# Optimization experiments

Measured on AMD Instinct MI355X. Metric: run time of the kernel, lower is better.

Reference implementation:

```python
import jax
import jax.numpy as jnp
from jax import lax

D_MODEL = 1024
BATCH = 8
SEQ = 4096
DEPTH = 2

GRID_W = 64
CTX_LEN = 256
NORM_EPS = 1e-6
N_MOD = 6

POOL_WINDOWS = (2, 4, 8, 16)
POOL_WIDTH = D_MODEL // 4
POOL_GROUP = POOL_WIDTH // len(POOL_WINDOWS)

MLA_HEADS = 8
MLA_NOPE = 64
MLA_ROPE = 32
MLA_V = 64
MLA_Q_RANK = 384
MLA_KV_RANK = 256
MLA_WIDTH = MLA_HEADS * MLA_V
Q_BLOCK = 128
ROPE_BASE = 10000.0

RWKV_HEAD = 64
RWKV_WIDTH = D_MODEL // 4
RWKV_HEADS = RWKV_WIDTH // RWKV_HEAD
DECAY_RANK = 64
AAA_RANK = 64
GATE_RANK = 128
RWKV_GN_EPS = 64e-5
RWKV_SIZES = (RWKV_WIDTH, RWKV_WIDTH, RWKV_WIDTH, DECAY_RANK, DECAY_RANK, AAA_RANK, AAA_RANK, GATE_RANK)
RWKV_IN = 3 * RWKV_WIDTH + 2 * DECAY_RANK + 2 * AAA_RANK + GATE_RANK

N_BRANCH = 3
IN_SIZES = (POOL_WIDTH, MLA_Q_RANK, MLA_KV_RANK, MLA_ROPE, RWKV_IN, N_BRANCH * D_MODEL)
IN_COLS = POOL_WIDTH + MLA_Q_RANK + MLA_KV_RANK + MLA_ROPE + RWKV_IN + N_BRANCH * D_MODEL
D_FF = 4 * D_MODEL


def split_cols(z, sizes):
    idx = []
    acc = 0
    for s in sizes[:-1]:
        acc += s
        idx.append(acc)
    return jnp.split(z, idx, axis=-1)


def rms_norm(x, g, eps=NORM_EPS):
    xf = x.astype(jnp.float32)
    y = xf * lax.rsqrt(jnp.mean(xf * xf, axis=-1, keepdims=True) + eps)
    return (y * g).astype(x.dtype)


def modulate(h, shift, scale):
    return h * (1.0 + scale) + shift


def axial_rope_tables(n_tokens):
    rows = n_tokens // GRID_W
    row = jnp.repeat(jnp.arange(rows), GRID_W).astype(jnp.float32)
    col = jnp.tile(jnp.arange(GRID_W), rows).astype(jnp.float32)
    n_freq = MLA_ROPE // 4
    inv_freq = jnp.power(ROPE_BASE, -jnp.arange(n_freq, dtype=jnp.float32) / n_freq)
    ang = jnp.concatenate([row[:, None] * inv_freq, col[:, None] * inv_freq], axis=-1)
    return jnp.cos(ang), jnp.sin(ang)


def apply_rope(x, cos, sin):
    half = MLA_ROPE // 2
    cos = cos.astype(x.dtype)
    sin = sin.astype(x.dtype)
    x1, x2 = x[..., :half], x[..., half:]
    return jnp.concatenate([x1 * cos - x2 * sin, x1 * sin + x2 * cos], axis=-1)


def pool_mixer(u, pool_w, pool_scale):
    B, L, _ = u.shape
    uf = u.astype(jnp.float32)
    csum = jnp.concatenate([jnp.zeros((B, 1, POOL_WIDTH), jnp.float32), jnp.cumsum(uf, axis=1)], axis=1)
    t = jnp.arange(L)
    groups = []
    for gi, win in enumerate(POOL_WINDOWS):
        sl = slice(gi * POOL_GROUP, (gi + 1) * POOL_GROUP)
        lo = jnp.clip(t - win // 2, 0, L)
        hi = jnp.clip(t + win // 2, 0, L)
        total = jnp.take(csum[..., sl], hi, axis=1) - jnp.take(csum[..., sl], lo, axis=1)
        mean = total / (hi - lo).astype(jnp.float32)[:, None]
        groups.append(mean - uf[..., sl])
    pooled = jnp.stack(groups, axis=2).astype(u.dtype)
    y = jnp.einsum('blgc,gcd->blgd', pooled, pool_w).reshape(B, L, POOL_WIDTH)
    return y * pool_scale


def mla_queries(q_c, p):
    B, L, _ = q_c.shape
    q = (rms_norm(q_c, p['mla_q_norm']) @ p['mla_w_uq']).reshape(B, L, MLA_HEADS, MLA_NOPE + MLA_ROPE)
    q_nope = rms_norm(q[..., :MLA_NOPE], p['qk_gain_q'][:MLA_NOPE])
    q_rope = rms_norm(q[..., MLA_NOPE:], p['qk_gain_q'][MLA_NOPE:])
    return q_nope, q_rope


def mla_keys(kv_c, k_r, p):
    B, L, _ = kv_c.shape
    kv = (rms_norm(kv_c, p['mla_kv_norm']) @ p['mla_w_ukv']).reshape(B, L, MLA_HEADS, MLA_NOPE + MLA_V)
    k_nope = rms_norm(kv[..., :MLA_NOPE], p['qk_gain_k'][:MLA_NOPE])
    v = kv[..., MLA_NOPE:]
    k_rope = rms_norm(k_r, p['qk_gain_k'][MLA_NOPE:])
    return k_nope, k_rope, v


def attend(qn, qr, kn, kr, v):
    s = jnp.einsum('bqhd,bkhd->bhqk', qn, kn) + jnp.einsum('bqhd,bkd->bhqk', qr, kr)
    s = s.astype(jnp.float32) * ((MLA_NOPE + MLA_ROPE) ** -0.5)
    prob = jax.nn.softmax(s, axis=-1)
    return jnp.einsum('bhqk,bkhd->bqhd', prob.astype(v.dtype), v)


def latent_attention(qn, qr, kn, kr, v):
    B, L, H, _ = qn.shape
    nb = L // Q_BLOCK

    def blocks(a):
        return jnp.moveaxis(a.reshape((B, nb, Q_BLOCK) + a.shape[2:]), 1, 0)

    out = lax.map(lambda q: attend(q[0], q[1], kn, kr, v), (blocks(qn), blocks(qr)))
    return jnp.moveaxis(out, 0, 1).reshape(B, L, H * MLA_V)


def bidir_shift(z, mu_prev, mu_next):
    zp = jnp.pad(z, ((0, 0), (1, 0), (0, 0)))[:, :-1]
    zn = jnp.pad(z, ((0, 0), (0, 1), (0, 0)))[:, 1:]
    return z + mu_prev * (zp - z) + mu_next * (zn - z)


def rwkv_prepare(z, p):
    B, L, _ = z.shape
    z = bidir_shift(z.astype(jnp.float32), p['rwkv_mu'][0], p['rwkv_mu'][1])
    r, k, v, wd_f, wd_b, ad_f, ad_b, gd = split_cols(z, RWKV_SIZES)

    def heads(t):
        return t.reshape(B, L, RWKV_HEADS, RWKV_HEAD).astype(jnp.float32)

    kk = heads(k * p['rwkv_kk'])
    kk = kk * lax.rsqrt(jnp.maximum(jnp.sum(kk * kk, axis=-1, keepdims=True), 1e-24))
    dirs = []
    for d, (wd, ad) in enumerate(((wd_f, ad_f), (wd_b, ad_b))):
        w_log = -jax.nn.softplus(-(p['rwkv_w0'][d] + jnp.tanh(wd) @ p['rwkv_w2'][d])) - 0.5
        decay = jnp.exp(-jnp.exp(w_log.astype(jnp.float32)))
        a = jax.nn.sigmoid(p['rwkv_a0'][d] + ad @ p['rwkv_a2'][d])
        k_d = k * (1.0 + (a - 1.0) * p['rwkv_ka'][d])
        a_h = heads(a)
        dirs.append((heads(decay), heads(k_d), -kk, kk * a_h))
    return heads(r), heads(v), gd, dirs


def rwkv7_scan(s0, r, decay, k, a_vec, b_vec, v, reverse, emit):
    def step(S, inp):
        r_t, w_t, k_t, a_t, b_t, v_t = inp
        sa = jnp.einsum('bhvk,bhk->bhv', S, a_t)
        S = S * w_t[:, :, None, :] + sa[..., None] * b_t[:, :, None, :] + v_t[..., None] * k_t[:, :, None, :]
        y = jnp.einsum('bhvk,bhk->bhv', S, r_t) if emit else None
        return S, y

    xs = tuple(jnp.moveaxis(t, 1, 0) for t in (r, decay, k, a_vec, b_vec, v))
    S, ys = lax.scan(step, s0, xs, reverse=reverse)
    return S, (jnp.moveaxis(ys, 0, 1) if emit else None)


def rwkv_readout(y, r, v, k_f, k_b, gd, p):
    B, L = y.shape[:2]
    mu = jnp.mean(y, axis=-1, keepdims=True)
    var = jnp.mean(jnp.square(y - mu), axis=-1, keepdims=True)
    yn = ((y - mu) * lax.rsqrt(var + RWKV_GN_EPS)).reshape(B, L, RWKV_WIDTH) * p['rwkv_ln_w'] + p['rwkv_ln_b']
    bonus = jnp.sum(r * (0.5 * (k_f + k_b)) * p['rwkv_rk'], axis=-1, keepdims=True) * v
    g = jax.nn.sigmoid(gd) @ p['rwkv_g2']
    return (yn + bonus.reshape(B, L, RWKV_WIDTH)) * g


def merge_branches(o_pool, o_mla, o_rwkv, gate_cols, p):
    g_pool, g_mla, g_rwkv = jnp.split(jax.nn.sigmoid(gate_cols), N_BRANCH, axis=-1)
    m = (g_pool * (o_pool @ p['w_br_pool'])
         + g_mla * (o_mla @ p['w_br_mla'])
         + g_rwkv * (o_rwkv @ p['w_br_rwkv']))
    return m @ p['w_o']


def mixer_sublayer(h_l, h_c, p, cos, sin, need_ctx):
    B, L, _ = h_l.shape
    Lc = h_c.shape[1]
    pool_l, qc_l, kvc_l, kr_l, rw_l, gate_l = split_cols(h_l @ p['w_in'], IN_SIZES)
    pool_c, qc_c, kvc_c, kr_c, rw_c, gate_c = split_cols(h_c @ p['w_in'], IN_SIZES)

    o_pool_l = pool_mixer(pool_l, p['pool_w'], p['pool_scale'])

    kn_c, krn_c, v_c = mla_keys(kvc_c, kr_c, p)
    kn_l, krn_l, v_l = mla_keys(kvc_l, kr_l, p)
    krn_l = apply_rope(krn_l, cos, sin)
    qn_l, qr_l = mla_queries(qc_l, p)
    qr_l = apply_rope(qr_l, cos[:, None, :], sin[:, None, :])
    o_mla_l = latent_attention(qn_l, qr_l,
                               jnp.concatenate([kn_l, kn_c], axis=1),
                               jnp.concatenate([krn_l, krn_c], axis=1),
                               jnp.concatenate([v_l, v_c], axis=1))

    r_c, vr_c, gd_c, dirs_c = rwkv_prepare(rw_c, p)
    r_l, vr_l, gd_l, dirs_l = rwkv_prepare(rw_l, p)
    s0 = jnp.zeros((B, RWKV_HEADS, RWKV_HEAD, RWKV_HEAD), jnp.float32)
    ys_l = []
    ys_c = []
    for d in range(2):
        rev = d == 1
        s_ctx, yc = rwkv7_scan(s0, r_c, *dirs_c[d], vr_c, rev, need_ctx)
        _, yl = rwkv7_scan(s_ctx, r_l, *dirs_l[d], vr_l, rev, True)
        ys_l.append(yl)
        ys_c.append(yc)
    o_rwkv_l = rwkv_readout(ys_l[0] + ys_l[1], r_l, vr_l, dirs_l[0][1], dirs_l[1][1], gd_l, p)

    out_l = merge_branches(o_pool_l, o_mla_l, o_rwkv_l, gate_l, p)
    if not need_ctx:
        return out_l, None

    o_pool_c = pool_mixer(pool_c, p['pool_w'], p['pool_scale'])
    qn_c, qr_c = mla_queries(qc_c, p)
    o_mla_c = attend(qn_c, qr_c, kn_c, krn_c, v_c).reshape(B, Lc, MLA_WIDTH)
    o_rwkv_c = rwkv_readout(ys_c[0] + ys_c[1], r_c, vr_c, dirs_c[0][1], dirs_c[1][1], gd_c, p)
    out_c = merge_branches(o_pool_c, o_mla_c, o_rwkv_c, gate_c, p)
    return out_l, out_c


def sq_relu_mlp(h, w1, w2):
    return jnp.square(jax.nn.relu(h @ w1)) @ w2


def setup_inputs(seed: int = 0) -> dict:
    key = jax.random.key(seed)
    keys = iter(jax.random.split(key, 48))

    def nrm(shape, scale):
        return scale * jax.random.normal(next(keys), shape, jnp.float32)

    D = D_MODEL
    return {
        'x': nrm((BATCH, SEQ, D), 1.0),
        'c': nrm((BATCH, D), 1.0),
# ... rest of the reference not shown
```

## Files before the change

kernel.hip:

```cpp
#include <hip/hip_runtime.h>
#include <hip/hip_cooperative_groups.h>
#include <stdint.h>
#include <cstdio>
namespace cg = cooperative_groups;

typedef unsigned short u16;
typedef __attribute__((ext_vector_type(8))) short bf16x8;
typedef __attribute__((ext_vector_type(4))) float f32x4;
typedef __attribute__((ext_vector_type(16))) float f32x16;
typedef __bf16 bf16x2_t __attribute__((ext_vector_type(2)));
typedef float float2_t __attribute__((ext_vector_type(2)));

#define DI __device__ __forceinline__

constexpr int D = 1024, NB = 8, L = 4096, LC = 256, LK = 4352;
constexpr int NTL = NB * L;
constexpr int NTC = NB * LC;
constexpr int NT = NTL + NTC;
constexpr int INC = 5152;
constexpr int ZA = 928;
constexpr int ZR = 1152;
constexpr int DFF = 4096;

constexpr size_t al256(size_t x) { return (x + 255) / 256 * 256; }
// ... 357 lines not shown
  for (int i = 0; i < 4; ++i) {
    const int c = tid + i * 256, row = c >> 3, kc = (c & 7) * 8;
    *(uint4*)(As + row * LDT + kc) = ra[i];
    if (i < NBI) *(uint4*)(Bs + row * LDT + kc) = rb[i];
  }
  __syncthreads();
  const int nk = K >> 6;
  for (int kt = 0; kt < nk; ++kt) {
    const int cur = kt & 1;
    if (kt + 1 < nk) {
      const int k0 = (kt + 1) * 64;
#pragma unroll
      for (int i = 0; i < 4; ++i) ra[i] = la.load(i, m0, k0);
#pragma unroll
      for (int i = 0; i < NBI; ++i) {
        const int c = tid + i * 256, row = c >> 3, kc = (c & 7) * 8;
        rb[i] = *(const uint4*)(Bt + (size_t)(n0 + row) * ldb + k0 + kc);
      }
    }
    const u16* Ac = As + cur * 128 * LDT + (wr * 64 + lr) * LDT + lq * 8;
    const u16* Bc = Bs + cur * 128 * LDT + (wc * 16 * NI + lr) * LDT + lq * 8;
#pragma unroll
    for (int ks = 0; ks < 2; ++ks) {
      bf16x8 af[4], bfr[NI];
#pragma unroll
      for (int mi = 0; mi < 4; ++mi) af[mi] = *(const bf16x8*)(Ac + mi * 16 * LDT + ks * 32);
#pragma unroll
      for (int ni = 0; ni < NI; ++ni) bfr[ni] = *(const bf16x8*)(Bc + ni * 16 * LDT + ks * 32);
#pragma unroll
      for (int mi = 0; mi < 4; ++mi)
#pragma unroll
        for (int ni = 0; ni < NI; ++ni)
          acc[mi][ni] = __builtin_amdgcn_mfma_f32_16x16x32_bf16(bfr[ni], af[mi], acc[mi][ni], 0, 0, 0);
    }
    if (kt + 1 < nk) {
      const int nxt = cur ^ 1;
#pragma unroll
      for (int i = 0; i < 4; ++i) {
        const int c = tid + i * 256, row = c >> 3, kc = (c & 7) * 8;
        *(uint4*)(As + nxt * 128 * LDT + row * LDT + kc) = ra[i];
        if (i < NBI) *(uint4*)(Bs + nxt * 128 * LDT + row * LDT + kc) = rb[i];
      }
    }
    __syncthreads();
  }
}
template <int NI>
DI void zero_acc(f32x4 (&acc)[4][NI]) {
#pragma unroll
  for (int i = 0; i < 4; ++i)
#pragma unroll
    for (int j = 0; j < NI; ++j) acc[i][j] = f32x4{0.f, 0.f, 0.f, 0.f};
}
template <int NI, bool BATCH = false>
DI void gemm256(f32x4 (&acc)[8][NI], const u16* __restrict__ A, int lda, const u16* __restrict__ Bt, int ldb, int K, int m0, int n0, char* smem) {
  LAUNDER_IDS
  const int lane = tid__ & 63, wave = tid__ >> 6, wr = wave >> 1, wc = wave & 1, lr = lane & 15, lq = lane >> 4;
  constexpr int NBW = NI / 2;
  constexpr int STAGE = 16384 + NI * 2 * 1024;
  constexpr int LPS = 4 + NBW;
  const int srow = lane >> 2, scol = ((lane & 3) ^ ((lane >> 5) << 1)) * 8;
  const u16* Ag = A + (size_t)(m0 + wave * 64 + srow) * lda + scol;
  const u16* Bg = Bt + (size_t)(n0 + wave * NBW * 16 + srow) * ldb + scol;
  char* la = smem + (wave * 4) * 1024 + lane * 16;
  char* lb = smem + 16384 + (wave * NBW) * 1024 + lane * 16;
#define G256_ISSUE(S, K0) do { \
    _Pragma("unroll") for (int j_ = 0; j_ < 4; ++j_) \
      __builtin_amdgcn_global_load_lds((const unsigned*)(Ag + (size_t)j_ * 16 * lda + (K0)), (__attribute__((address_space(3))) unsigned*)(la + (S) * STAGE + j_ * 1024), 16, 0, 0); \
    _Pragma("unroll") for (int j_ = 0; j_ < NBW; ++j_) \
      __builtin_amdgcn_global_load_lds((const unsigned*)(Bg + (size_t)j_ * 16 * ldb + (K0)), (__attribute__((address_space(3))) unsigned*)(lb + (S) * STAGE + j_ * 1024), 16, 0, 0); \
  } while (0)
  const int nk = K >> 5;
  G256_ISSUE(0, 0);
  if (nk > 1) G256_ISSUE(1, 32);
  const int foff = lr * 64 + ((lq ^ ((lr >> 3) << 1)) * 16);
  int st = 0;
  for (int kt = 0; kt < nk; ++kt) {
    if (kt + 1 < nk) asm volatile("s_waitcnt vmcnt(%0) lgkmcnt(0)" :: "n"(LPS) : "memory");
    else asm volatile("s_waitcnt vmcnt(0) lgkmcnt(0)" ::: "memory");
    __builtin_amdgcn_s_barrier();
    if (kt + 2 < nk) { const int s2 = st >= 1 ? st - 1 : 2; G256_ISSUE(s2, (kt + 2) * 32); }
    const char* sb = smem + st * STAGE + foff;
    bf16x8 af[8], bfr[NI];
#pragma unroll
    for (int mi = 0; mi < 8; ++mi) af[mi] = *(const bf16x8*)(sb + (wr * 8 + mi) * 1024);
#pragma unroll
    for (int ni = 0; ni < NI; ++ni) bfr[ni] = *(const bf16x8*)(sb + 16384 + (wc * NI + ni) * 1024);
#pragma unroll
    for (int mi = 0; mi < 8; ++mi)
#pragma unroll
      for (int ni = 0; ni < NI; ++ni)
        acc[mi][ni] = __builtin_amdgcn_mfma_f32_16x16x32_bf16(bfr[ni], af[mi], acc[mi][ni], 0, 0, 0);
    st = st == 2 ? 0 : st + 1;
  }
  asm volatile("s_waitcnt lgkmcnt(0)" ::: "memory");
  __builtin_amdgcn_s_barrier();
#undef G256_ISSUE
}
template <int NI>
DI void zero_acc8(f32x4 (&acc)[8][NI]) {
#pragma unroll
  for (int i = 0; i < 8; ++i)
#pragma unroll
    for (int j = 0; j < NI; ++j) acc[i][j] = f32x4{0.f, 0.f, 0.f, 0.f};
}
#define EPI_BEGIN const int lr1_ = launder_v(lr), lq1_ = launder_v(lq), wr1_ = launder_v(wr), wc1_ = launder_v(wc); { const int lr = lr1_, lq = lq1_, wr = wr1_, wc = wc1_; (void)lr; (void)lq; (void)wr; (void)wc;
#define EPI_END }
#define WAVE_COORDS const int lane = tid__ & 63, wave = tid__ >> 6, wr = wave >> 1, wc = wave & 1, lr = lane & 15, lq = lane >> 4; (void)wr; (void)wc; (void)lr; (void)lq;

DI void phase_zgemm(const Params& p, int l, char* smem) {
  LAUNDER_IDS
  WAVE_COORDS
  const u16* Wt = (const u16*)(p.ws + OFF_W + (size_t)l * W_LAYER + WO_WIN);
  const u16* hb = (const u16*)(p.ws + OFF_HB1);
  u16* za = (u16*)(p.ws + OFF_R2); u16* zr = (u16*)(p.ws + OFF_R1);
  for (int it = 0;; ++it) {
    int tm, tn;
    if (!tile_map(it, NT / 256, 17, blk__, gridDim.x, tm, tn)) break;
    const int m0 = tm * 256, n0 = tn * 128;
    f32x4 acc[8][4]; zero_acc8<4>(acc);
    gemm256<4, false>(acc, hb, 1024, Wt, 1024, 1024, m0, n0, smem);
    EPI_BEGIN
#pragma unroll
    for (int mi = 0; mi < 8; ++mi) {
      const int m = m0 + wr * 128 + mi * 16 + lr;
#pragma unroll
      for (int ni = 0; ni < 4; ++ni) {
        const int n = n0 + wc * 64 + ni * 16 + lq * 4;
        uint2 v; v.x = pack2(acc[mi][ni][0], acc[mi][ni][1]); v.y = pack2(acc[mi][ni][2], acc[mi][ni][3]);
        if (n < ZA) *(uint2*)(za + (size_t)m * ZA + n) = v;
        else if (n < ZA + ZR) *(uint2*)(zr + (size_t)m * ZR + (n - ZA)) = v;
      }
    }
    EPI_END
  }
}

DI void phase_tokA(const Params& p, int l) {
  LAUNDER_IDS
  const int wave = tid__ >> 6, lane = tid__ & 63;
  const u16* za = (const u16*)(p.ws + OFF_R2);
  float* rsq = (float*)(p.ws + OFF_RSQ); float* rskv = (float*)(p.ws + OFF_RSKV);
  u16* krb = (u16*)(p.ws + OFF_KR);
  u16* pooled = (u16*)(p.ws + OFF_R4);
  const float* rt = (const float*)(p.ws + OFF_ROPE);
  const float* gk = p.in[I_GK] + l * 96;
  for (int r = blk__ * 4 + wave; r < NT; r += gridDim.x * 4) {
    const u16* z = za + (size_t)r * ZA;
    const bool lat = r < NTL;
    const int b = lat ? r >> 12 : (r - NTL) >> 8;
    const int t = lat ? r & 4095 : (r - NTL) & 255;
    const int Ls = lat ? L : LC;
    const int pos = lat ? t : 4096 + t;
    float sq = 0.f, skv = 0.f;
#pragma unroll
    for (int i = 0; i < 6; ++i) { const float v = bf2f(z[256 + i * 64 + lane]); sq += v * v; }
#pragma unroll
    for (int i = 0; i < 4; ++i) { const float v = bf2f(z[640 + i * 64 + lane]); skv += v * v; }
    sq = wavesum(sq); skv = wavesum(skv);
    if (lane == 0) { rsq[r] = rsqrtf(sq * (1.f / 384.f) + 1e-6f); rskv[r] = rsqrtf(skv * (1.f / 256.f) + 1e-6f); }
    {
      const int d = lane & 31;
      float kr = bf2f(z[896 + d]);
      float ss = rowsum16(kr * kr);
      { const int si = __builtin_bit_cast(int, ss);
        ss = __builtin_bit_cast(float, __builtin_amdgcn_readlane(si, 0)) + __builtin_bit_cast(float, __builtin_amdgcn_readlane(si, 16)); }
      kr = kr * rsqrtf(ss * (1.f / 32.f) + 1e-6f) * gk[64 + d];
      const float other = __shfl_xor(kr, 16, 64);
      float outv = kr;
      if (lat) {
        const int i = d & 15;
        const int pp = i < 8 ? (t >> 6) : (t & 63);
        const float cs = rt[(pp * 8 + (i & 7)) * 2], sn = rt[(pp * 8 + (i & 7)) * 2 + 1];
        outv = d < 16 ? kr * cs - other * sn : other * sn + kr * cs;
// ... 40 lines not shown
  }
  const float* mu0 = PV; const float* mu1 = PV + ZR; const float* kkw = PV + 2 * ZR;
  const float* w0p = kkw + 256; const float* a0p = w0p + 512; const float* kap = a0p + 512;
  for (int tile = blk__; tile < NT / 16; tile += gridDim.x) {
    const int r0 = tile * 16;
    const bool lat = r0 < NTL;
    const int t0 = lat ? r0 & 4095 : (r0 - NTL) & 255;
    const int Ls = lat ? L : LC;
    __syncthreads();
    {
      uint4 v[11];
#pragma unroll
      for (int i = 0; i < 11; ++i) {
        const int c = tid + i * 256;
        const int ri = c / 144, ch = c - ri * 144;
        const int tt = t0 - 1 + ri;
        const int cc = min(c, 18 * 144 - 1);
        const int rc = cc / 144, chc = cc - rc * 144;
        const int ttc = min(max(t0 - 1 + rc, 0), Ls - 1);
        const uint4 ld = *(const uint4*)(zr + (size_t)(r0 - t0 + ttc) * ZR + chc * 8);
        const bool ok = (c < 18 * 144) && (tt >= 0) && (tt < Ls);
        v[i] = ok ? ld : make_uint4(0, 0, 0, 0);
      }
#pragma unroll
      for (int i = 0; i < 11; ++i) {
        const int c = tid + i * 256;
        const int ri = c / 144, ch = c - ri * 144;
        if (c < 18 * 144) {
          *(uint2*)(Zs + ri * ZSL + ch * 8) = make_uint2(v[i].x, v[i].y);
          *(uint2*)(Zs + ri * ZSL + ch * 8 + 4) = make_uint2(v[i].z, v[i].w);
        }
      }
    }
    __syncthreads();
#pragma unroll 4
    for (int e = tid; e < 16 * 384; e += 256) {
      const int i = e / 384, c = e - i * 384, zc = 768 + c;
      const float z = bf2f(Zs[(i + 1) * ZSL + zc]), zp = bf2f(Zs[i * ZSL + zc]), zn = bf2f(Zs[(i + 2) * ZSL + zc]);
      float v = z + mu0[zc] * (zp - z) + mu1[zc] * (zn - z);
      if (c < 128) v = 1.f - 2.f / (1.f + __expf(2.f * v)); else if (c >= 256) v = sigmoidf_(v);
      TA[i * TAL + c] = f2bf(v);
    }
    __syncthreads();
    const int row = r0 + lr;
    auto shifted4 = [&](int zc, float (&out)[4]) {
      const uint2 c0 = *(const uint2*)(Zs + (lr + 1) * ZSL + zc), cp = *(const uint2*)(Zs + lr * ZSL + zc), cn = *(const uint2*)(Zs + (lr + 2) * ZSL + zc);
      const float4 m0 = *(const float4*)(mu0 + zc), m1 = *(const float4*)(mu1 + zc);
      float z, zp, zn;
      z = bflo(c0.x); zp = bflo(cp.x); zn = bflo(cn.x); out[0] = z + m0.x * (zp - z) + m1.x * (zn - z);
      z = bfhi(c0.x); zp = bfhi(cp.x); zn = bfhi(cn.x); out[1] = z + m0.y * (zp - z) + m1.y * (zn - z);
      z = bflo(c0.y); zp = bflo(cp.y); zn = bflo(cn.y); out[2] = z + m0.z * (zp - z) + m1.z * (zn - z);
      z = bfhi(c0.y); zp = bfhi(cp.y); zn = bfhi(cn.y); out[3] = z + m0.w * (zp - z) + m1.w * (zn - z);
    };
    auto product = [&](f32x4 (&ac)[4], const u16* W, int Kq, int off) {
#pragma unroll
      for (int ni = 0; ni < 4; ++ni) ac[ni] = f32x4{0.f, 0.f, 0.f, 0.f};
#pragma unroll 2
      for (int ks = 0; ks < Kq / 32; ++ks) {
        const bf16x8 bop = *(const bf16x8*)(TA + lr * TAL + off + ks * 32 + lq * 8);
#pragma unroll
        for (int ni = 0; ni < 4; ++ni) {
          const bf16x8 aop = *(const bf16x8*)(W + (size_t)(wave * 64 + ni * 16 + lr) * Kq + ks * 32 + lq * 8);
          ac[ni] = __builtin_amdgcn_mfma_f32_16x16x32_bf16(aop, bop, ac[ni], 0, 0, 0);
        }
      }
      __builtin_amdgcn_sched_barrier(0);
    };
    float ss = 0.f;
#pragma unroll
    for (int ni = 0; ni < 4; ++ni) {
      const int ch = wave * 64 + ni * 16 + lq * 4;
      float kx[4]; shifted4(256 + ch, kx);
      const float4 kw = *(const float4*)(kkw + ch);
      const float a0 = kx[0] * kw.x, a1 = kx[1] * kw.y, a2 = kx[2] * kw.z, a3 = kx[3] * kw.w;
      ss += a0 * a0 + a1 * a1 + a2 * a2 + a3 * a3;
    }
    ss += __shfl_xor(ss, 16, 64); ss += __shfl_xor(ss, 32, 64);
    const float kinv = rsqrtf(fmaxf(ss, 1e-24f));
    {
      f32x4 ag[4];
      product(ag, (const u16*)(wl + WO_RG2), 128, 256);
#pragma unroll
      for (int ni = 0; ni < 4; ++ni) {
        const int ch = wave * 64 + ni * 16 + lq * 4;
        const size_t o = (size_t)row * 256 + ch;
        float rx[4], kx[4], vx[4];
        shifted4(ch, rx); shifted4(256 + ch, kx); shifted4(512 + ch, vx);
        const float4 kw = *(const float4*)(kkw + ch);
        *(uint2*)(sc + SA_R * (size_t)NT * 256 + o) = make_uint2(pack2(rx[0], rx[1]), pack2(rx[2], rx[3]));
        *(uint2*)(sc + SA_V * (size_t)NT * 256 + o) = make_uint2(pack2(vx[0], vx[1]), pack2(vx[2], vx[3]));
        *(uint2*)(sc + SA_KKN * (size_t)NT * 256 + o) = make_uint2(pack2(-kx[0] * kw.x * kinv, -kx[1] * kw.y * kinv), pack2(-kx[2] * kw.z * kinv, -kx[3] * kw.w * kinv));
        *(uint2*)(sc + SA_G * (size_t)NT * 256 + o) = make_uint2(pack2(ag[ni][0], ag[ni][1]), pack2(ag[ni][2], ag[ni][3]));
        __builtin_amdgcn_sched_barrier(0);
      }
    }
#pragma unroll 1
    for (int d = 0; d < 2; ++d) {
      f32x4 aw[4], aa[4];
      product(aw, (const u16*)(wl + WO_RW2) + (size_t)d * 256 * 64, 64, d * 64);
      product(aa, (const u16*)(wl + WO_RA2) + (size_t)d * 256 * 64, 64, 128 + d * 64);
      __builtin_amdgcn_sched_barrier(0);
      u16* oOMW = sc + (d ? SA_OMWB : SA_OMWF) * (size_t)NT * 256;
      u16* oKD = sc + (d ? SA_KDB : SA_KDF) * (size_t)NT * 256;
      u16* oB = sc + (d ? SA_BB : SA_BF) * (size_t)NT * 256;
#pragma unroll
      for (int ni = 0; ni < 4; ++ni) {
        const int ch = wave * 64 + ni * 16 + lq * 4;
        const size_t o = (size_t)row * 256 + ch;
        float kx[4]; shifted4(256 + ch, kx);
        const float4 kw = *(const float4*)(kkw + ch);
        const float kkn[4] = {kx[0] * kw.x * kinv, kx[1] * kw.y * kinv, kx[2] * kw.z * kinv, kx[3] * kw.w * kinv};
        const float4 w0 = *(const float4*)(w0p + d * 256 + ch);
        const float4 a0 = *(const float4*)(a0p + d * 256 + ch);
        const float4 ka = *(const float4*)(kap + d * 256 + ch);
        const float w0a[4] = {w0.x, w0.y, w0.z, w0.w}, a0a[4] = {a0.x, a0.y, a0.z, a0.w}, kaa[4] = {ka.x, ka.y, ka.z, ka.w};
        float omw[4], kd[4], bb[4];
#pragma unroll
        for (int j = 0; j < 4; ++j) {
          const float xw = -(w0a[j] + aw[ni][j]);
          const float sp = fmaxf(xw, 0.f) + __logf(1.f + __expf(-fabsf(xw)));
          const float wlog = -sp - 0.5f;
          const float e = __expf(wlog);
          omw[j] = 1.f - __expf(-e);
          const float a = sigmoidf_(a0a[j] + aa[ni][j]);
          kd[j] = kx[j] * (1.f + (a - 1.f) * kaa[j]);
          bb[j] = kkn[j] * a;
        }
        *(uint2*)(oOMW + o) = make_uint2(pack2(omw[0], omw[1]), pack2(omw[2], omw[3]));
        *(uint2*)(oKD + o) = make_uint2(pack2(kd[0], kd[1]), pack2(kd[2], kd[3]));
        *(uint2*)(oB + o) = make_uint2(pack2(bb[0], bb[1]), pack2(bb[2], bb[3]));
        __builtin_amdgcn_sched_barrier(0);
      }
    }
  }
}

DI size_t qk_index(int m, int h) {
  const bool lat = m < NTL;
  const int b = lat ? m >> 12 : (m - NTL) >> 8;
  const int pos = lat ? m & 4095 : 4096 + ((m - NTL) & 255);
  return ((size_t)(b * 8 + h) * LK + pos) * 96;
}
DI void phase_qkv(const Params& p, int l, char* smem) {
  LAUNDER_IDS
  WAVE_COORDS
  const char* wl = p.ws + OFF_W + (size_t)l * W_LAYER;
  const u16* za = (const u16*)(p.ws + OFF_R2);
  const float* rsq0 = (const float*)(p.ws + OFF_RSQ); const float* rskv0 = (const float*)(p.ws + OFF_RSKV);
  u16* Qb = (u16*)(p.ws + OFF_R1); u16* Kb = (u16*)(p.ws + OFF_R1 + SZ_Q); u16* Vt = (u16*)(p.ws + OFF_R1 + 2 * SZ_Q);
  const float* rt0 = (const float*)(p.ws + OFF_ROPE);
  const float* gq0 = p.in[I_GQ] + l * 96; const float* gk0 = p.in[I_GK] + l * 96;
  const float QS = 0.10206207261596577f * 1.4426950408889634f;
  constexpr int NTM = NT / 256;
  for (int it = 0;; ++it) {
    int tm, tn;
    if (!tile_map(it, NTM, 6, blk__, gridDim.x, tm, tn)) break;
    f32x4 acc[8][4]; zero_acc8<4>(acc);
    {
      const int m0 = tm * 256, n0 = tn * 128;
      gemm256<4>(acc, za + 256, ZA, (const u16*)(wl + WO_UQ), 384, 384, m0, n0, smem);
      EPI_BEGIN
      const float* gq = gq0; const float* rt = rt0; const float* rsq = rsq0;
      asm volatile("" : "+v"(gq), "+v"(rt), "+v"(rsq));
      const int nw = n0 + wc * 64;
#pragma unroll
      for (int mi = 0; mi < 8; ++mi) {
        __builtin_amdgcn_sched_barrier(0);
        const int m = m0 + wr * 128 + mi * 16 + lr;
        const float rs = rsq[m];
        if (nw < 512) {
          const int h = nw >> 6;
          float ss = 0.f;
#pragma unroll
          for (int ni = 0; ni < 4; ++ni)
#pragma unroll
            for (int j = 0; j < 4; ++j) { const float v = acc[mi][ni][j] * rs; ss += v * v; }
          ss += __shfl_xor(ss, 16, 64); ss += __shfl_xor(ss, 32, 64);
          const float f = rs * rsqrtf(ss * (1.f / 64.f) + 1e-6f) * QS;
          u16* dst = Qb + qk_index(m, h);
#pragma unroll
          for (int ni = 0; ni < 4; ++ni) {
            const int d = ni * 16 + lq * 4;
            const float4 g = *(const float4*)(gq + d);
            *(uint2*)(dst + d) = make_uint2(pack2(acc[mi][ni][0] * f * g.x, acc[mi][ni][1] * f * g.y), pack2(acc[mi][ni][2] * f * g.z, acc[mi][ni][3] * f * g.w));
          }
        } else {
          const bool lat = m < NTL;
          const int tt = m & 4095;
#pragma unroll
          for (int hh = 0; hh < 2; ++hh) {
            __builtin_amdgcn_sched_barrier(0);
            const int h = ((nw - 512) >> 5) + hh;
            float ss = 0.f;
#pragma unroll
            for (int ni = 0; ni < 2; ++ni)
#pragma unroll
              for (int j = 0; j < 4; ++j) { const float v = acc[mi][hh * 2 + ni][j] * rs; ss += v * v; }
            ss += __shfl_xor(ss, 16, 64); ss += __shfl_xor(ss, 32, 64);
            const float f = rs * rsqrtf(ss * (1.f / 32.f) + 1e-6f) * QS;
            const int i0 = lq * 4;
            const float4 g1 = *(const float4*)(gq + 64 + i0), g2 = *(const float4*)(gq + 80 + i0);
            const float g1a[4] = {g1.x, g1.y, g1.z, g1.w}, g2a[4] = {g2.x, g2.y, g2.z, g2.w};
            float o1[4], o2[4];
#pragma unroll
            for (int j = 0; j < 4; ++j) {
              const float x1 = acc[mi][hh * 2][j] * f * g1a[j], x2 = acc[mi][hh * 2 + 1][j] * f * g2a[j];
              float cs = 1.f, sn = 0.f;
              if (lat) {
                const int i = i0 + j;
                const int pp = i < 8 ? (tt >> 6) : (tt & 63);
                cs = rt[(pp * 8 + (i & 7)) * 2]; sn = rt[(pp * 8 + (i & 7)) * 2 + 1];
              }
              o1[j] = x1 * cs - x2 * sn; o2[j] = x1 * sn + x2 * cs;
            }
            u16* dst = Qb + qk_index(m, h) + 64;
            *(uint2*)(dst + i0) = make_uint2(pack2(o1[0], o1[1]), pack2(o1[2], o1[3]));
            *(uint2*)(dst + 16 + i0) = make_uint2(pack2(o2[0], o2[1]), pack2(o2[2], o2[3]));
          }
        }
      }
      EPI_END
    }
  }
  __builtin_amdgcn_sched_barrier(0);
  for (int it = 0;; ++it) {
    int tm, tn;
    if (!tile_map(it, NTM, 8, blk__, gridDim.x, tm, tn)) break;
    f32x4 acc[8][4]; zero_acc8<4>(acc);
    {
      const int h = tn, m0 = tm * 256, n0 = h * 128;
      gemm256<4>(acc, za + 640, ZA, (const u16*)(wl + WO_UKV), 256, 256, m0, n0, smem);
      EPI_BEGIN
      const float* gk = gk0; const float* rskv = rskv0;
      asm volatile("" : "+v"(gk), "+v"(rskv));
#pragma unroll
      for (int mi = 0; mi < 8; ++mi) {
        __builtin_amdgcn_sched_barrier(0);
        const int m = m0 + wr * 128 + mi * 16 + lr;
        const float rs = rskv[m];
        if (wc == 0) {
          float ss = 0.f;
#pragma unroll
          for (int ni = 0; ni < 4; ++ni)
#pragma unroll
            for (int j = 0; j < 4; ++j) { const float v = acc[mi][ni][j] * rs; ss += v * v; }
          ss += __shfl_xor(ss, 16, 64); ss += __shfl_xor(ss, 32, 64);
          const float f = rs * rsqrtf(ss * (1.f / 64.f) + 1e-6f);
          u16* dst = Kb + qk_index(m, h);
#pragma unroll
          for (int ni = 0; ni < 4; ++ni) {
            const int d = ni * 16 + lq * 4;
            const float4 g = *(const float4*)(gk + d);
            *(uint2*)(dst + d) = make_uint2(pack2(acc[mi][ni][0] * f * g.x, acc[mi][ni][1] * f * g.y), pack2(acc[mi][ni][2] * f * g.z, acc[mi][ni][3] * f * g.w));
          }
          *(uint4*)(dst + 64 + lq * 8) = *(const uint4*)((const u16*)(p.ws + OFF_KR) + (size_t)m * 32 + lq * 8);
        } else {
          const bool lat = m < NTL;
          const int b = lat ? m >> 12 : (m - NTL) >> 8;
          const int pos = lat ? m & 4095 : 4096 + ((m - NTL) & 255);
          u16* dst = Vt + (size_t)(b * 8 + h) * 64 * LK + pos + (size_t)(lq * 4) * LK;
#pragma unroll
          for (int ni = 0; ni < 4; ++ni) {
            asm volatile("" : "+v"(dst));
#pragma unroll
            for (int j = 0; j < 4; ++j) dst[j * LK] = f2bf(acc[mi][ni][j] * rs);
            dst += 16 * LK;
          }
        }
      }
      EPI_END
    }
  }
}

DI int scan_row(int b, int dir, int s) {
  if (s < LC) return NTL + b * LC + (dir ? LC - 1 - s : s);
  const int t = s - LC;
  return b * L + (dir ? L - 1 - t : t);
}
DI void phase_scan(const Params& p, char* smem) {
  LAUNDER_IDS
  const int blk = blk__;
  if (blk >= 256) return;
  const int tid = tid__, lane = tid & 63, wave = tid >> 6, kq = lane & 15, rg = lane >> 4;
// ... 191 lines not shown
  float y[4] = {bflo(yf.x) + bflo(yb.x), bfhi(yf.x) + bfhi(yb.x), bflo(yf.y) + bflo(yb.y), bfhi(yf.y) + bfhi(yb.y)};
  const float rr[4] = {bflo(ur.x), bfhi(ur.x), bflo(ur.y), bfhi(ur.y)};
  const float vv[4] = {bflo(uv.x), bfhi(uv.x), bflo(uv.y), bfhi(uv.y)};
  const float km[4] = {0.5f * (bflo(kf.x) + bflo(kb.x)), 0.5f * (bfhi(kf.x) + bfhi(kb.x)), 0.5f * (bflo(kf.y) + bflo(kb.y)), 0.5f * (bfhi(kf.y) + bfhi(kb.y))};
  const float gg[4] = {bflo(ug.x), bfhi(ug.x), bflo(ug.y), bfhi(ug.y)};
  const float4 rk4 = *(const float4*)(p.in[I_RK] + l * 256 + lane * 4);
  const float4 lw4 = *(const float4*)(p.in[I_LNW] + l * 256 + lane * 4);
  const float4 lb4 = *(const float4*)(p.in[I_LNB] + l * 256 + lane * 4);
  const float rk[4] = {rk4.x, rk4.y, rk4.z, rk4.w}, lw[4] = {lw4.x, lw4.y, lw4.z, lw4.w}, lb[4] = {lb4.x, lb4.y, lb4.z, lb4.w};
  float s = y[0] + y[1] + y[2] + y[3];
  s = rowsum16(s);
  const float mu = s * (1.f / 64.f);
  float q = 0.f, bn = 0.f;
#pragma unroll
  for (int j = 0; j < 4; ++j) { const float d = y[j] - mu; q += d * d; bn += rr[j] * km[j] * rk[j]; }
  q = rowsum16(q); bn = rowsum16(bn);
  const float rstd = rsqrtf(q * (1.f / 64.f) + 64e-5f);
  float ov[4];
#pragma unroll
  for (int j = 0; j < 4; ++j) ov[j] = ((y[j] - mu) * rstd * lw[j] + lb[j] + bn * vv[j]) * gg[j];
  u16* orw = (u16*)(p.ws + OFF_R3 + SA_KKN * SZ_TOK256 + (size_t)NT * 512 * 2);
  *(uint2*)(orw + o) = make_uint2(pack2(ov[0], ov[1]), pack2(ov[2], ov[3]));
}

DI void phase_attn(const Params& p, int l, char* smem) {
  LAUNDER_IDS
  __shared__ int qslot_sh;
  const int nattn = (l == 0) ? 2048 + 128 : 2048;
  unsigned* ctr = (unsigned*)(p.ws + OFF_BAR) + 16 + l * 16;
  for (;;) {
    __syncthreads();
    if (tid__ == 0) qslot_sh = (int)__hip_atomic_fetch_add(ctr, 1u, __ATOMIC_RELAXED, __HIP_MEMORY_SCOPE_AGENT);
    __syncthreads();
    const int it = qslot_sh;
    if (it >= nattn) break;
    attn_item(p, it, smem);
  }
}
DI void phase_readout(const Params& p, int l, int Mout) {
  LAUNDER_IDS
  const int wave = tid__ >> 6;
  for (int r = blk__ * 4 + wave; r < Mout; r += gridDim.x * 4) readout_row(p, l, r);
}

DI void phase_merge(const Params& p, int l, int Mout, char* smem) {
  LAUNDER_IDS
  WAVE_COORDS
  const char* wl = p.ws + OFF_W + (size_t)l * W_LAYER;
  const u16* hg = (const u16*)(p.ws + OFF_HBG);
  const u16* opool = (const u16*)(p.ws + OFF_R4);
  const u16* omla = (const u16*)(p.ws + OFF_OMLA);
  const u16* orw = (const u16*)(p.ws + OFF_R3 + SA_KKN * SZ_TOK256) + (size_t)NT * 512;
  u16* mo = (u16*)(p.ws + OFF_R1);
  const int ntm = Mout / 256;
  for (int it = 0;; ++it) {
    int tm, tn;
    if (!tile_map(it, ntm, 16, blk__, gridDim.x, tm, tn)) break;
    const int m0 = tm * 256, n0 = tn * 64;
    f32x4 msum[8][2]; zero_acc8<2>(msum);
#pragma unroll 1
    for (int br = 0; br < 3; ++br) {
      unsigned gpk[8][2][2];
      {
        f32x4 ag[8][2]; zero_acc8<2>(ag);
        gemm256<2>(ag, hg, 1024, (const u16*)(wl + WO_WIN) + (size_t)(2080 + br * 1024) * 1024, 1024, 1024, m0, n0, smem);
#pragma unroll
        for (int mi = 0; mi < 8; ++mi)
#pragma unroll
          for (int ni = 0; ni < 2; ++ni) {
            gpk[mi][ni][0] = pack2(sigmoidf_(ag[mi][ni][0]), sigmoidf_(ag[mi][ni][1]));
            gpk[mi][ni][1] = pack2(sigmoidf_(ag[mi][ni][2]), sigmoidf_(ag[mi][ni][3]));
          }
      }
      __builtin_amdgcn_sched_barrier(0);
      f32x4 ab[8][2]; zero_acc8<2>(ab);
      {
        const int Kb = br == 1 ? 512 : 256;
        const u16* Ab = br == 0 ? opool : br == 1 ? omla : orw;
        const u16* Wb = (const u16*)(wl + (br == 0 ? WO_BRP : br == 1 ? WO_BRM : WO_BRR));
        gemm256<2>(ab, Ab, Kb, Wb, Kb, Kb, m0, n0, smem);
      }
#pragma unroll
      for (int mi = 0; mi < 8; ++mi)
#pragma unroll
        for (int ni = 0; ni < 2; ++ni) {
          msum[mi][ni][0] += bflo(gpk[mi][ni][0]) * ab[mi][ni][0];
          msum[mi][ni][1] += bfhi(gpk[mi][ni][0]) * ab[mi][ni][1];
          msum[mi][ni][2] += bflo(gpk[mi][ni][1]) * ab[mi][ni][2];
          msum[mi][ni][3] += bfhi(gpk[mi][ni][1]) * ab[mi][ni][3];
        }
      __builtin_amdgcn_sched_barrier(0);
    }
#pragma unroll
    for (int mi = 0; mi < 8; ++mi) {
      const int m = m0 + wr * 128 + mi * 16 + lr;
#pragma unroll
      for (int ni = 0; ni < 2; ++ni) {
        const int n = n0 + wc * 32 + ni * 16 + lq * 4;
        *(uint2*)(mo + (size_t)m * 1024 + n) = make_uint2(pack2(msum[mi][ni][0], msum[mi][ni][1]), pack2(msum[mi][ni][2], msum[mi][ni][3]));
      }
    }
  }
}

DI void phase_resid(const Params& p, const u16* A, int K, const u16* Bt, const float* gate  ,
                    const float* xl_in, const float* xc_in, float* xl_out, float* xc_out, int Mout, char* smem) {
  LAUNDER_IDS
  WAVE_COORDS
  const int ntm = Mout / 256;
  for (int it = 0;; ++it) {
    int tm, tn;
    if (!tile_map(it, ntm, 8, blk__, gridDim.x, tm, tn)) break;
    const int m0 = tm * 256, n0 = tn * 128;
    f32x4 acc[8][4]; zero_acc8<4>(acc);
    gemm256<4, false>(acc, A, K, Bt, K, K, m0, n0, smem);
    EPI_BEGIN
#pragma unroll
    for (int mi = 0; mi < 8; ++mi) {
      const int m = m0 + wr * 128 + mi * 16 + lr;
      const int b9 = m < NTL ? m >> 12 : 8;
      const float* xi = xrow(xl_in, xc_in, m);
      float* xo = m < NTL ? xl_out + (size_t)m * D : xc_out + (size_t)(m - NTL) * D;
#pragma unroll
      for (int ni = 0; ni < 4; ++ni) {
        const int n = n0 + wc * 64 + ni * 16 + lq * 4;
        const float4 g = *(const float4*)(gate + (size_t)b9 * 6144 + n);
        const float4 xv = *(const float4*)(xi + n);
        float4 ov;
        ov.x = xv.x + g.x * acc[mi][ni][0]; ov.y = xv.y + g.y * acc[mi][ni][1]; ov.z = xv.z + g.z * acc[mi][ni][2]; ov.w = xv.w + g.w * acc[mi][ni][3];
        *(float4*)(xo + n) = ov;
      }
      __builtin_amdgcn_sched_barrier(0);
    }
    EPI_END
  }
}
DI void phase_mlp1(const Params& p, int l, int Mout, char* smem) {
  LAUNDER_IDS
  WAVE_COORDS
  const char* wl = p.ws + OFF_W + (size_t)l * W_LAYER;
  const u16* hb = (const u16*)(p.ws + OFF_HB2);
  u16* U = (u16*)(p.ws + OFF_R1);
  const int ntm = Mout / 256;
  for (int it = 0;; ++it) {
    int tm, tn;
    if (!tile_map(it, ntm, 32, blk__, gridDim.x, tm, tn)) break;
    const int m0 = tm * 256, n0 = tn * 128;
    f32x4 acc[8][4]; zero_acc8<4>(acc);
    gemm256<4, false>(acc, hb, 1024, (const u16*)(wl + WO_W1), 1024, 1024, m0, n0, smem);
    EPI_BEGIN
#pragma unroll
    for (int mi = 0; mi < 8; ++mi) {
      const int m = m0 + wr * 128 + mi * 16 + lr;
#pragma unroll
      for (int ni = 0; ni < 4; ++ni) {
        const int n = n0 + wc * 64 + ni * 16 + lq * 4;
        float v[4];
#pragma unroll
        for (int j = 0; j < 4; ++j) { const float a = fmaxf(acc[mi][ni][j], 0.f); v[j] = a * a; }
        *(uint2*)(U + (size_t)m * DFF + n) = make_uint2(pack2(v[0], v[1]), pack2(v[2], v[3]));
      }
      __builtin_amdgcn_sched_barrier(0);
    }
    EPI_END
  }
}

__global__ void __launch_bounds__(256, 2) fwd_megakernel(Params pk) {
  __shared__ __attribute__((aligned(16))) char smem[73728];
  cg::grid_group grid = cg::this_grid();
  if (threadIdx.x == 0) { g_base_sh[0] = (unsigned long long)pk.ws; g_base_sh[1] = (unsigned long long)pk.out; }
  xcd_barrier_post((unsigned*)(pk.ws + OFF_BAR));
  __syncthreads();
  phase_prep(pk, smem);
  if (pk.ws == nullptr) grid.sync();
  xcd_barrier();
  phase_tables(pk);
  xcd_barrier();
#define CTXBUF ((float*)(p.ws + OFF_CTX))
#define XLP (l == 0 ? p.in[I_X] : (const float*)p.out)
#define XCP (l == 0 ? p.in[I_CTX] : (const float*)CTXBUF)
#define MOUT (l == 0 ? NT : NTL)
#define WLP (p.ws + OFF_W + (size_t)l * W_LAYER)
#define TABP(nrm) ((const float*)(p.ws + OFF_TAB) + (size_t)(l * 2 + (nrm)) * 9 * 2048)
#define MODP(j) ((const float*)(p.ws + OFF_MODS) + (size_t)l * 9 * 6144 + (j) * 1024)
#ifndef PROBE_Q
#define PROBE_Q -1
#endif
#pragma nounroll
  for (int ph = 0; ph < 22; ++ph) {
    const int l = ph >= 11 ? 1 : 0, q = ph - l * 11;
    Params p = pk;
    {
      asm volatile("" ::: "memory");
      unsigned long long w_ = g_base_sh[0], o_ = g_base_sh[1];
      unsigned wl_ = (unsigned)w_, wh_ = (unsigned)(w_ >> 32), ol_ = (unsigned)o_, oh_ = (unsigned)(o_ >> 32);
      wl_ = __builtin_amdgcn_readfirstlane(wl_); wh_ = __builtin_amdgcn_readfirstlane(wh_); ol_ = __builtin_amdgcn_readfirstlane(ol_); oh_ = __builtin_amdgcn_readfirstlane(oh_);
      asm volatile("" : "+s"(wl_), "+s"(wh_), "+s"(ol_), "+s"(oh_));
      p.ws = (char*)(((unsigned long long)wh_ << 32) | wl_); p.out = (float*)(((unsigned long long)oh_ << 32) | ol_);
    }
#pragma nounroll
    for (int rep = 0; rep < (q == PROBE_Q ? 2 : 1); ++rep)
// ... 39 lines not shown
```

Baseline: 6.790 ms.

## Retile branch-gate GEMM to 128x128 and preload RWKV LoRA weights

Generalizes gemm256 to a templated M-tile (MI) so the branch-mix phase can use 128x128 tiles (4x4 fragments per wave) instead of 256x64, which balances A/B operand reuse and changes how many tiles are spread across blocks. Separately, the RWKV token phase now loads all weight fragments for the small 128- and 64-wide projections before issuing MFMAs, and fuses the w and a products into one interleaved loop to expose more memory-level parallelism. This adds register pressure from the preloaded fragments and changes tile counts and LDS stage sizes for the gate phase.

```diff
diff --git a/kernel.hip b/kernel.hip
--- a/kernel.hip
+++ b/kernel.hip
@@ -433,20 +433,23 @@
 #pragma unroll
     for (int j = 0; j < NI; ++j) acc[i][j] = f32x4{0.f, 0.f, 0.f, 0.f};
 }
-template <int NI, bool BATCH = false>
-DI void gemm256(f32x4 (&acc)[8][NI], const u16* __restrict__ A, int lda, const u16* __restrict__ Bt, int ldb, int K, int m0, int n0, char* smem) {
+template <int MI, int NI>
+DI void gemm256(f32x4 (&acc)[MI][NI], const u16* __restrict__ A, int lda, const u16* __restrict__ Bt, int ldb, int K, int m0, int n0, char* smem) {
   LAUNDER_IDS
   const int lane = tid__ & 63, wave = tid__ >> 6, wr = wave >> 1, wc = wave & 1, lr = lane & 15, lq = lane >> 4;
+  constexpr int NAW = MI / 2;
   constexpr int NBW = NI / 2;
-  constexpr int STAGE = 16384 + NI * 2 * 1024;
-  constexpr int LPS = 4 + NBW;
+  constexpr int ABYTES = MI * 2 * 1024;
+  constexpr int STAGE = ABYTES + NI * 2 * 1024;
+  constexpr int LPS = NAW + NBW;
+  static_assert(3 * STAGE <= 73728, "ring does not fit");
   const int srow = lane >> 2, scol = ((lane & 3) ^ ((lane >> 5) << 1)) * 8;
-  const u16* Ag = A + (size_t)(m0 + wave * 64 + srow) * lda + scol;
+  const u16* Ag = A + (size_t)(m0 + wave * NAW * 16 + srow) * lda + scol;
   const u16* Bg = Bt + (size_t)(n0 + wave * NBW * 16 + srow) * ldb + scol;
-  char* la = smem + (wave * 4) * 1024 + lane * 16;
-  char* lb = smem + 16384 + (wave * NBW) * 1024 + lane * 16;
+  char* la = smem + (wave * NAW) * 1024 + lane * 16;
+  char* lb = smem + ABYTES + (wave * NBW) * 1024 + lane * 16;
 #define G256_ISSUE(S, K0) do { \
-    _Pragma("unroll") for (int j_ = 0; j_ < 4; ++j_) \
+    _Pragma("unroll") for (int j_ = 0; j_ < NAW; ++j_) \
       __builtin_amdgcn_global_load_lds((const unsigned*)(Ag + (size_t)j_ * 16 * lda + (K0)), (__attribute__((address_space(3))) unsigned*)(la + (S) * STAGE + j_ * 1024), 16, 0, 0); \
     _Pragma("unroll") for (int j_ = 0; j_ < NBW; ++j_) \
       __builtin_amdgcn_global_load_lds((const unsigned*)(Bg + (size_t)j_ * 16 * ldb + (K0)), (__attribute__((address_space(3))) unsigned*)(lb + (S) * STAGE + j_ * 1024), 16, 0, 0); \
@@ -462,13 +465,13 @@
     __builtin_amdgcn_s_barrier();
     if (kt + 2 < nk) { const int s2 = st >= 1 ? st - 1 : 2; G256_ISSUE(s2, (kt + 2) * 32); }
     const char* sb = smem + st * STAGE + foff;
-    bf16x8 af[8], bfr[NI];
-#pragma unroll
-    for (int mi = 0; mi < 8; ++mi) af[mi] = *(const bf16x8*)(sb + (wr * 8 + mi) * 1024);
-#pragma unroll
-    for (int ni = 0; ni < NI; ++ni) bfr[ni] = *(const bf16x8*)(sb + 16384 + (wc * NI + ni) * 1024);
-#pragma unroll
-    for (int mi = 0; mi < 8; ++mi)
+    bf16x8 af[MI], bfr[NI];
+#pragma unroll
+    for (int mi = 0; mi < MI; ++mi) af[mi] = *(const bf16x8*)(sb + (wr * MI + mi) * 1024);
+#pragma unroll
+    for (int ni = 0; ni < NI; ++ni) bfr[ni] = *(const bf16x8*)(sb + ABYTES + (wc * NI + ni) * 1024);
+#pragma unroll
+    for (int mi = 0; mi < MI; ++mi)
 #pragma unroll
       for (int ni = 0; ni < NI; ++ni)
         acc[mi][ni] = __builtin_amdgcn_mfma_f32_16x16x32_bf16(bfr[ni], af[mi], acc[mi][ni], 0, 0, 0);
@@ -478,10 +481,10 @@
   __builtin_amdgcn_s_barrier();
 #undef G256_ISSUE
 }
-template <int NI>
-DI void zero_acc8(f32x4 (&acc)[8][NI]) {
-#pragma unroll
-  for (int i = 0; i < 8; ++i)
+template <int MI, int NI>
+DI void zero_accm(f32x4 (&acc)[MI][NI]) {
+#pragma unroll
+  for (int i = 0; i < MI; ++i)
 #pragma unroll
     for (int j = 0; j < NI; ++j) acc[i][j] = f32x4{0.f, 0.f, 0.f, 0.f};
 }
@@ -499,8 +502,8 @@
     int tm, tn;
     if (!tile_map(it, NT / 256, 17, blk__, gridDim.x, tm, tn)) break;
     const int m0 = tm * 256, n0 = tn * 128;
-    f32x4 acc[8][4]; zero_acc8<4>(acc);
-    gemm256<4, false>(acc, hb, 1024, Wt, 1024, 1024, m0, n0, smem);
+    f32x4 acc[8][4]; zero_accm<8, 4>(acc);
+    gemm256<8, 4>(acc, hb, 1024, Wt, 1024, 1024, m0, n0, smem);
     EPI_BEGIN
 #pragma unroll
     for (int mi = 0; mi < 8; ++mi) {
@@ -647,16 +650,41 @@
       z = bflo(c0.y); zp = bflo(cp.y); zn = bflo(cn.y); out[2] = z + m0.z * (zp - z) + m1.z * (zn - z);
       z = bfhi(c0.y); zp = bfhi(cp.y); zn = bfhi(cn.y); out[3] = z + m0.w * (zp - z) + m1.w * (zn - z);
     };
-    auto product = [&](f32x4 (&ac)[4], const u16* W, int Kq, int off) {
+    auto product128 = [&](f32x4 (&ac)[4], const u16* W, int off) {
+      bf16x8 aop[4][4];
+#pragma unroll
+      for (int ks = 0; ks < 4; ++ks)
+#pragma unroll
+        for (int ni = 0; ni < 4; ++ni) aop[ks][ni] = *(const bf16x8*)(W + (size_t)(wave * 64 + ni * 16 + lr) * 128 + ks * 32 + lq * 8);
 #pragma unroll
       for (int ni = 0; ni < 4; ++ni) ac[ni] = f32x4{0.f, 0.f, 0.f, 0.f};
-#pragma unroll 2
-      for (int ks = 0; ks < Kq / 32; ++ks) {
+#pragma unroll
+      for (int ks = 0; ks < 4; ++ks) {
         const bf16x8 bop = *(const bf16x8*)(TA + lr * TAL + off + ks * 32 + lq * 8);
 #pragma unroll
+        for (int ni = 0; ni < 4; ++ni) ac[ni] = __builtin_amdgcn_mfma_f32_16x16x32_bf16(aop[ks][ni], bop, ac[ni], 0, 0, 0);
+      }
+      __builtin_amdgcn_sched_barrier(0);
+    };
+    auto product64x2 = [&](f32x4 (&ac0)[4], f32x4 (&ac1)[4], const u16* W0, const u16* W1, int off0, int off1) {
+      bf16x8 a0[2][4], a1[2][4];
+#pragma unroll
+      for (int ks = 0; ks < 2; ++ks)
+#pragma unroll
         for (int ni = 0; ni < 4; ++ni) {
-          const bf16x8 aop = *(const bf16x8*)(W + (size_t)(wave * 64 + ni * 16 + lr) * Kq + ks * 32 + lq * 8);
-          ac[ni] = __builtin_amdgcn_mfma_f32_16x16x32_bf16(aop, bop, ac[ni], 0, 0, 0);
+          a0[ks][ni] = *(const bf16x8*)(W0 + (size_t)(wave * 64 + ni * 16 + lr) * 64 + ks * 32 + lq * 8);
+          a1[ks][ni] = *(const bf16x8*)(W1 + (size_t)(wave * 64 + ni * 16 + lr) * 64 + ks * 32 + lq * 8);
+        }
+#pragma unroll
+      for (int ni = 0; ni < 4; ++ni) { ac0[ni] = f32x4{0.f, 0.f, 0.f, 0.f}; ac1[ni] = f32x4{0.f, 0.f, 0.f, 0.f}; }
+#pragma unroll
+      for (int ks = 0; ks < 2; ++ks) {
+        const bf16x8 b0 = *(const bf16x8*)(TA + lr * TAL + off0 + ks * 32 + lq * 8);
+        const bf16x8 b1 = *(const bf16x8*)(TA + lr * TAL + off1 + ks * 32 + lq * 8);
+#pragma unroll
+        for (int ni = 0; ni < 4; ++ni) {
+          ac0[ni] = __builtin_amdgcn_mfma_f32_16x16x32_bf16(a0[ks][ni], b0, ac0[ni], 0, 0, 0);
+          ac1[ni] = __builtin_amdgcn_mfma_f32_16x16x32_bf16(a1[ks][ni], b1, ac1[ni], 0, 0, 0);
         }
       }
       __builtin_amdgcn_sched_barrier(0);
@@ -674,7 +702,7 @@
     const float kinv = rsqrtf(fmaxf(ss, 1e-24f));
     {
       f32x4 ag[4];
-      product(ag, (const u16*)(wl + WO_RG2), 128, 256);
+      product128(ag, (const u16*)(wl + WO_RG2), 256);
 #pragma unroll
       for (int ni = 0; ni < 4; ++ni) {
         const int ch = wave * 64 + ni * 16 + lq * 4;
@@ -692,9 +720,7 @@
 #pragma unroll 1
     for (int d = 0; d < 2; ++d) {
       f32x4 aw[4], aa[4];
-      product(aw, (const u16*)(wl + WO_RW2) + (size_t)d * 256 * 64, 64, d * 64);
-      product(aa, (const u16*)(wl + WO_RA2) + (size_t)d * 256 * 64, 64, 128 + d * 64);
-      __builtin_amdgcn_sched_barrier(0);
+      product64x2(aw, aa, (const u16*)(wl + WO_RW2) + (size_t)d * 256 * 64, (const u16*)(wl + WO_RA2) + (size_t)d * 256 * 64, d * 64, 128 + d * 64);
       u16* oOMW = sc + (d ? SA_OMWB : SA_OMWF) * (size_t)NT * 256;
       u16* oKD = sc + (d ? SA_KDB : SA_KDF) * (size_t)NT * 256;
       u16* oB = sc + (d ? SA_BB : SA_BF) * (size_t)NT * 256;
@@ -750,10 +776,10 @@
   for (int it = 0;; ++it) {
     int tm, tn;
     if (!tile_map(it, NTM, 6, blk__, gridDim.x, tm, tn)) break;
-    f32x4 acc[8][4]; zero_acc8<4>(acc);
+    f32x4 acc[8][4]; zero_accm<8, 4>(acc);
     {
       const int m0 = tm * 256, n0 = tn * 128;
-      gemm256<4>(acc, za + 256, ZA, (const u16*)(wl + WO_UQ), 384, 384, m0, n0, smem);
+      gemm256<8, 4>(acc, za + 256, ZA, (const u16*)(wl + WO_UQ), 384, 384, m0, n0, smem);
       EPI_BEGIN
       const float* gq = gq0; const float* rt = rt0; const float* rsq = rsq0;
       asm volatile("" : "+v"(gq), "+v"(rt), "+v"(rsq));
@@ -821,10 +847,10 @@
   for (int it = 0;; ++it) {
     int tm, tn;
     if (!tile_map(it, NTM, 8, blk__, gridDim.x, tm, tn)) break;
-    f32x4 acc[8][4]; zero_acc8<4>(acc);
+    f32x4 acc[8][4]; zero_accm<8, 4>(acc);
     {
       const int h = tn, m0 = tm * 256, n0 = h * 128;
-      gemm256<4>(acc, za + 640, ZA, (const u16*)(wl + WO_UKV), 256, 256, m0, n0, smem);
+      gemm256<8, 4>(acc, za + 640, ZA, (const u16*)(wl + WO_UKV), 256, 256, m0, n0, smem);
       EPI_BEGIN
       const float* gk = gk0; const float* rskv = rskv0;
       asm volatile("" : "+v"(gk), "+v"(rskv));
@@ -1122,38 +1148,38 @@
   const u16* omla = (const u16*)(p.ws + OFF_OMLA);
   const u16* orw = (const u16*)(p.ws + OFF_R3 + SA_KKN * SZ_TOK256) + (size_t)NT * 512;
   u16* mo = (u16*)(p.ws + OFF_R1);
-  const int ntm = Mout / 256;
+  const int ntm = Mout / 128;
   for (int it = 0;; ++it) {
     int tm, tn;
-    if (!tile_map(it, ntm, 16, blk__, gridDim.x, tm, tn)) break;
-    const int m0 = tm * 256, n0 = tn * 64;
-    f32x4 msum[8][2]; zero_acc8<2>(msum);
+    if (!tile_map(it, ntm, 8, blk__, gridDim.x, tm, tn)) break;
+    const int m0 = tm * 128, n0 = tn * 128;
+    f32x4 msum[4][4]; zero_accm<4, 4>(msum);
 #pragma unroll 1
     for (int br = 0; br < 3; ++br) {
-      unsigned gpk[8][2][2];
+      unsigned gpk[4][4][2];
       {
-        f32x4 ag[8][2]; zero_acc8<2>(ag);
-        gemm256<2>(ag, hg, 1024, (const u16*)(wl + WO_WIN) + (size_t)(2080 + br * 1024) * 1024, 1024, 1024, m0, n0, smem);
-#pragma unroll
-        for (int mi = 0; mi < 8; ++mi)
-#pragma unroll
-          for (int ni = 0; ni < 2; ++ni) {
+        f32x4 ag[4][4]; zero_accm<4, 4>(ag);
+        gemm256<4, 4>(ag, hg, 1024, (const u16*)(wl + WO_WIN) + (size_t)(2080 + br * 1024) * 1024, 1024, 1024, m0, n0, smem);
+#pragma unroll
+        for (int mi = 0; mi < 4; ++mi)
+#pragma unroll
+          for (int ni = 0; ni < 4; ++ni) {
             gpk[mi][ni][0] = pack2(sigmoidf_(ag[mi][ni][0]), sigmoidf_(ag[mi][ni][1]));
             gpk[mi][ni][1] = pack2(sigmoidf_(ag[mi][ni][2]), sigmoidf_(ag[mi][ni][3]));
           }
       }
       __builtin_amdgcn_sched_barrier(0);
-      f32x4 ab[8][2]; zero_acc8<2>(ab);
+      f32x4 ab[4][4]; zero_accm<4, 4>(ab);
       {
         const int Kb = br == 1 ? 512 : 256;
         const u16* Ab = br == 0 ? opool : br == 1 ? omla : orw;
         const u16* Wb = (const u16*)(wl + (br == 0 ? WO_BRP : br == 1 ? WO_BRM : WO_BRR));
-        gemm256<2>(ab, Ab, Kb, Wb, Kb, Kb, m0, n0, smem);
-      }
-#pragma unroll
-      for (int mi = 0; mi < 8; ++mi)
-#pragma unroll
-        for (int ni = 0; ni < 2; ++ni) {
+        gemm256<4, 4>(ab, Ab, Kb, Wb, Kb, Kb, m0, n0, smem);
+      }
+#pragma unroll
+      for (int mi = 0; mi < 4; ++mi)
+#pragma unroll
+        for (int ni = 0; ni < 4; ++ni) {
           msum[mi][ni][0] += bflo(gpk[mi][ni][0]) * ab[mi][ni][0];
           msum[mi][ni][1] += bfhi(gpk[mi][ni][0]) * ab[mi][ni][1];
           msum[mi][ni][2] += bflo(gpk[mi][ni][1]) * ab[mi][ni][2];
@@ -1161,15 +1187,17 @@
         }
       __builtin_amdgcn_sched_barrier(0);
     }
-#pragma unroll
-    for (int mi = 0; mi < 8; ++mi) {
-      const int m = m0 + wr * 128 + mi * 16 + lr;
-#pragma unroll
-      for (int ni = 0; ni < 2; ++ni) {
-        const int n = n0 + wc * 32 + ni * 16 + lq * 4;
+    EPI_BEGIN
+#pragma unroll
+    for (int mi = 0; mi < 4; ++mi) {
+      const int m = m0 + wr * 64 + mi * 16 + lr;
+#pragma unroll
+      for (int ni = 0; ni < 4; ++ni) {
+        const int n = n0 + wc * 64 + ni * 16 + lq * 4;
         *(uint2*)(mo + (size_t)m * 1024 + n) = make_uint2(pack2(msum[mi][ni][0], msum[mi][ni][1]), pack2(msum[mi][ni][2], msum[mi][ni][3]));
       }
     }
+    EPI_END
   }
 }
 
@@ -1182,8 +1210,8 @@
     int tm, tn;
     if (!tile_map(it, ntm, 8, blk__, gridDim.x, tm, tn)) break;
     const int m0 = tm * 256, n0 = tn * 128;
-    f32x4 acc[8][4]; zero_acc8<4>(acc);
-    gemm256<4, false>(acc, A, K, Bt, K, K, m0, n0, smem);
+    f32x4 acc[8][4]; zero_accm<8, 4>(acc);
+    gemm256<8, 4>(acc, A, K, Bt, K, K, m0, n0, smem);
     EPI_BEGIN
 #pragma unroll
     for (int mi = 0; mi < 8; ++mi) {
@@ -1216,8 +1244,8 @@
     int tm, tn;
     if (!tile_map(it, ntm, 32, blk__, gridDim.x, tm, tn)) break;
     const int m0 = tm * 256, n0 = tn * 128;
-    f32x4 acc[8][4]; zero_acc8<4>(acc);
-    gemm256<4, false>(acc, hb, 1024, (const u16*)(wl + WO_W1), 1024, 1024, m0, n0, smem);
+    f32x4 acc[8][4]; zero_accm<8, 4>(acc);
+    gemm256<8, 4>(acc, hb, 1024, (const u16*)(wl + WO_W1), 1024, 1024, m0, n0, smem);
     EPI_BEGIN
 #pragma unroll
     for (int mi = 0; mi < 8; ++mi) {
```

Measured after the change: 6.628 ms. 1.02x faster.
